# Kernel tuning notes

Measured on AMD Instinct MI355X. Metric: run time of the kernel, lower is better.

## Reference

```python
import math
import jax, jax.numpy as jnp
from jax import lax
import numpy as np

D_MODEL = 1024
BATCH = 8
SEQ = 4096
DEPTH = 2
DEC_BATCH = 16
DEC_SEQ = 2048

N_MEM = 256
EPS = 1e-6
NEG_INF = -1e30
DIL_GROUPS = ((128, 1), (512, 4), (2048, 16))
N_DIL = 3
DIL_HEADS = 4
DIL_HEAD_DIM = 128
DIL_WIDTH = N_DIL * DIL_HEADS * DIL_HEAD_DIM
DIL_OUT = DIL_HEADS * DIL_HEAD_DIM
MLA_HEADS = 8
MLA_Q_LORA = 384
MLA_KV_LORA = 256
MLA_NOPE = 64
MLA_ROPE = 32
MLA_QK = MLA_NOPE + MLA_ROPE
MLA_V = 64
MLA_OUT = MLA_HEADS * MLA_V
ROPE_THETA = 10000.0
Q_BLOCK = 128
MEM_HEADS = 4
MEM_HEAD_DIM = 128
MEM_WIDTH = MEM_HEADS * MEM_HEAD_DIM
N_BRANCH = 3
BRANCH_WIDTH = 512
D_FF = 4 * D_MODEL
IN_SPLITS = (DIL_WIDTH, DIL_WIDTH, DIL_WIDTH, MLA_Q_LORA, MLA_KV_LORA, MLA_ROPE, MEM_WIDTH, N_BRANCH * D_MODEL)
D_IN = 3 * DIL_WIDTH + MLA_Q_LORA + MLA_KV_LORA + MLA_ROPE + MEM_WIDTH + N_BRANCH * D_MODEL


def rmsnorm(x, g):
    xf = x.astype(jnp.float32)
    r = lax.rsqrt(jnp.mean(xf * xf, axis=-1, keepdims=True) + EPS)
    return (xf * r).astype(x.dtype) * g


def alibi_slopes():
    n = N_DIL * DIL_HEADS
    s = np.array([2.0 ** (-8.0 * (k + 1) / n) for k in range(n)], dtype=np.float32)
    return jnp.asarray(s.reshape(N_DIL, DIL_HEADS))


def split_cols(z):
    outs, off = [], 0
    for w in IN_SPLITS:
        outs.append(z[..., off:off + w])
        off += w
    return outs


def rope(x, S):
    half = MLA_ROPE // 2
    inv = ROPE_THETA ** (-jnp.arange(half, dtype=jnp.float32) * 2.0 / MLA_ROPE)
    ang = jnp.arange(S, dtype=jnp.float32)[:, None] * inv[None, :]
    c = jnp.cos(ang)[None, :, None, :].astype(x.dtype)
    s = jnp.sin(ang)[None, :, None, :].astype(x.dtype)
    x1, x2 = x[..., :half], x[..., half:]
    return jnp.concatenate([x1 * c - x2 * s, x1 * s + x2 * c], axis=-1)


def dilated_group(q, k, v, slopes, window, dilation):
    B, S, H, Dh = q.shape
    R = window // (2 * dilation)
    L = S // dilation
    nb = -(-L // R)
    Lp = nb * R

    def by_residue(t):
        t = t.reshape(B, L, dilation, H, Dh).transpose(0, 2, 1, 3, 4)
        return jnp.pad(t, ((0, 0), (0, 0), (0, Lp - L), (0, 0), (0, 0)))

    def windows(t):
        t = jnp.pad(by_residue(t), ((0, 0), (0, 0), (R, R), (0, 0), (0, 0)))
        t = t.reshape(B, dilation, nb + 2, R, H, Dh)
        return jnp.concatenate([t[:, :, :-2], t[:, :, 1:-1], t[:, :, 2:]], axis=3)

    qs = by_residue(q).reshape(B, dilation, nb, R, H, Dh)
    ks = windows(k)
    vs = windows(v)
    s = jnp.einsum('bgnqhd,bgnkhd->bghnqk', qs, ks).astype(jnp.float32) / math.sqrt(Dh)
    a = jnp.arange(R)[:, None]
    c = jnp.arange(3 * R)[None, :]
    rel = c - R - a
    ku = jnp.arange(nb)[:, None, None] * R - R + c[None]
    mask = (jnp.abs(rel)[None] <= R) & (ku >= 0) & (ku < L)
    dist = (jnp.abs(rel) * dilation).astype(jnp.float32)
    bias = -slopes.astype(jnp.float32)[:, None, None, None] * dist[None, None]
    s = jnp.where(mask, s + bias, NEG_INF)
    m = jnp.max(s, axis=-1, keepdims=True)
    p = jnp.exp(s - m)
    den = jnp.sum(p, axis=-1, keepdims=True)
    o = jnp.einsum('bghnqk,bgnkhd->bgnqhd', p.astype(v.dtype), vs).astype(jnp.float32)
    o = o / den[..., 0].transpose(0, 1, 3, 4, 2)[..., None]
    lse = (m + jnp.log(den))[..., 0].transpose(0, 1, 3, 4, 2)
    o = o.reshape(B, dilation, Lp, H, Dh)[:, :, :L].transpose(0, 2, 1, 3, 4).reshape(B, S, H, Dh)
    lse = lse.reshape(B, dilation, Lp, H)[:, :, :L].transpose(0, 2, 1, 3).reshape(B, S, H)
    return o, lse


def dilated_attention(q, k, v, q_g, k_g):
    B, S, _ = q.shape
    shp = (B, S, N_DIL, DIL_HEADS, DIL_HEAD_DIM)
    q = rmsnorm(q.reshape(shp), q_g)
    k = rmsnorm(k.reshape(shp), k_g)
    v = v.reshape(shp)
    slopes = alibi_slopes()
    outs, lses = [], []
    for g, (win, dil) in enumerate(DIL_GROUPS):
        o, l = dilated_group(q[:, :, g], k[:, :, g], v[:, :, g], slopes[g], win, dil)
        outs.append(o)
        lses.append(l)
    w = jax.nn.softmax(jnp.stack(lses, 0), axis=0)
    o = jnp.sum(w[..., None] * jnp.stack(outs, 0), axis=0)
    return o.reshape(B, S, DIL_OUT).astype(q.dtype)


def mla_attention(c_q, c_kv, k_rope, q_a_g, kv_a_g, w_q_b, w_kv_b, q_g, k_g):
    B, S, _ = c_q.shape
    q = (rmsnorm(c_q, q_a_g) @ w_q_b).reshape(B, S, MLA_HEADS, MLA_QK)
    kv = (rmsnorm(c_kv, kv_a_g) @ w_kv_b).reshape(B, S, MLA_HEADS, MLA_NOPE + MLA_V)
    k_nope, v = kv[..., :MLA_NOPE], kv[..., MLA_NOPE:]
    k = jnp.concatenate([k_nope, jnp.broadcast_to(k_rope[:, :, None, :], (B, S, MLA_HEADS, MLA_ROPE))], -1)
    q = rmsnorm(q, q_g)
    k = rmsnorm(k, k_g)
    q = jnp.concatenate([q[..., :MLA_NOPE], rope(q[..., MLA_NOPE:], S)], -1)
    k = jnp.concatenate([k[..., :MLA_NOPE], rope(k[..., MLA_NOPE:], S)], -1)
    scale = 1.0 / math.sqrt(MLA_QK)
    nq = S // Q_BLOCK
    qb = q.reshape(B, nq, Q_BLOCK, MLA_HEADS, MLA_QK).transpose(1, 0, 2, 3, 4)

    def block(qi):
        s = jnp.einsum('bqhd,bkhd->bhqk', qi, k).astype(jnp.float32) * scale
        p = jax.nn.softmax(s, axis=-1).astype(v.dtype)
        return jnp.einsum('bhqk,bkhd->bqhd', p, v)

    o = lax.map(block, qb)
    return o.transpose(1, 0, 2, 3, 4).reshape(B, S, MLA_OUT)


def memory_attention(q, mem, mem_g, w_mem_kv, q_g, k_g):
    B, S, _ = q.shape
    M = mem.shape[1]
    kv = rmsnorm(mem, mem_g) @ w_mem_kv
    k = rmsnorm(kv[..., :MEM_WIDTH].reshape(B, M, MEM_HEADS, MEM_HEAD_DIM), k_g)
    v = kv[..., MEM_WIDTH:].reshape(B, M, MEM_HEADS, MEM_HEAD_DIM)
    q = rmsnorm(q.reshape(B, S, MEM_HEADS, MEM_HEAD_DIM), q_g)
    s = jnp.einsum('bshd,bmhd->bhsm', q, k).astype(jnp.float32) / math.sqrt(MEM_HEAD_DIM)
    p = jax.nn.softmax(s, axis=-1).astype(v.dtype)
    return jnp.einsum('bhsm,bmhd->bshd', p, v).reshape(B, S, MEM_WIDTH)


def encoder_layer(x, mem, l, mix_norm, w_in, dil_q_norm, dil_k_norm, mla_q_a_norm, mla_kv_a_norm,
                  w_mla_q_b, w_mla_kv_b, mla_q_norm, mla_k_norm, mem_norm, w_mem_kv, mem_q_norm,
                  mem_k_norm, w_branch, w_out, ffn_norm, w_ff1, w_ff2):
    B, S, _ = x.shape
    h = rmsnorm(x, mix_norm[l])
    z = h @ w_in[l]
    dq, dk, dv, c_q, c_kv, k_rope, mq, gl = split_cols(z)
    a = dilated_attention(dq, dk, dv, dil_q_norm[l], dil_k_norm[l])
    b = mla_attention(c_q, c_kv, k_rope, mla_q_a_norm[l], mla_kv_a_norm[l], w_mla_q_b[l], w_mla_kv_b[l],
                      mla_q_norm[l], mla_k_norm[l])
    m = memory_attention(mq, mem, mem_norm[l], w_mem_kv[l], mem_q_norm[l], mem_k_norm[l])
    br = jnp.stack([a, b, m], axis=2)
    proj = jnp.einsum('bsnc,ncd->bsnd', br, w_branch[l])
    gates = jax.nn.sigmoid(gl.reshape(B, S, N_BRANCH, D_MODEL))
    x = x + jnp.sum(gates * proj, axis=2) @ w_out[l]
    h2 = rmsnorm(x, ffn_norm[l])
    x = x + jnp.square(jax.nn.relu(h2 @ w_ff1[l])) @ w_ff2[l]
    return x


def setup_inputs(seed: int = 0) -> dict:
    key = jax.random.key(seed)
    ks = jax.random.split(key, 24)
    f32 = jnp.float32

    def w(k, shape, fan_in):
        return jax.random.normal(k, shape, f32) * (fan_in ** -0.5)

    def gain(k, shape):
        return 1.0 + 0.02 * jax.random.normal(k, shape, f32)

    return {
        "x_prompt": jax.random.normal(ks[0], (BATCH, SEQ, D_MODEL), f32),
        "x_sample": jax.random.normal(ks[1], (DEC_BATCH, DEC_SEQ, D_MODEL), f32),
        "mem_prompt": jax.random.normal(ks[2], (BATCH, N_MEM, D_MODEL), f32),
        "mem_sample": jax.random.normal(ks[3], (DEC_BATCH, N_MEM, D_MODEL), f32),
        "mix_norm": gain(ks[4], (DEPTH, D_MODEL)),
        "w_in": w(ks[5], (DEPTH, D_MODEL, D_IN), D_MODEL),
        "dil_q_norm": gain(ks[6], (DEPTH, N_DIL, DIL_HEADS, DIL_HEAD_DIM)),
        "dil_k_norm": gain(ks[7], (DEPTH, N_DIL, DIL_HEADS, DIL_HEAD_DIM)),
        "mla_q_a_norm": gain(ks[8], (DEPTH, MLA_Q_LORA)),
        "mla_kv_a_norm": gain(ks[9], (DEPTH, MLA_KV_LORA)),
        "w_mla_q_b": w(ks[10], (DEPTH, MLA_Q_LORA, MLA_HEADS * MLA_QK), MLA_Q_LORA),
        "w_mla_kv_b": w(ks[11], (DEPTH, MLA_KV_LORA, MLA_HEADS * (MLA_NOPE + MLA_V)), MLA_KV_LORA),
        "mla_q_norm": gain(ks[12], (DEPTH, MLA_QK)),
        "mla_k_norm": gain(ks[13], (DEPTH, MLA_QK)),
        "mem_norm": gain(ks[14], (DEPTH, D_MODEL)),
        "w_mem_kv": w(ks[15], (DEPTH, D_MODEL, 2 * MEM_WIDTH), D_MODEL),
        "mem_q_norm": gain(ks[16], (DEPTH, MEM_HEAD_DIM)),
        "mem_k_norm": gain(ks[17], (DEPTH, MEM_HEAD_DIM)),
        "w_branch": w(ks[18], (DEPTH, N_BRANCH, BRANCH_WIDTH, D_MODEL), BRANCH_WIDTH),
        "w_out": w(ks[19], (DEPTH, D_MODEL, D_MODEL), D_MODEL),
        "ffn_norm": gain(ks[20], (DEPTH, D_MODEL)),
        "w_ff1": w(ks[21], (DEPTH, D_MODEL, D_FF), D_MODEL),
        "w_ff2": w(ks[22], (DEPTH, D_FF, D_MODEL), D_FF),
    }


def reference(x_prompt, x_sample, mem_prompt, mem_sample, mix_norm, w_in, dil_q_norm, dil_k_norm,
              mla_q_a_norm, mla_kv_a_norm, w_mla_q_b, w_mla_kv_b, mla_q_norm, mla_k_norm, mem_norm,
              w_mem_kv, mem_q_norm, mem_k_norm, w_branch, w_out, ffn_norm, w_ff1, w_ff2):
    yp = x_prompt
    ys = x_sample
    for l in range(DEPTH):
        yp = encoder_layer(yp, mem_prompt, l, mix_norm, w_in, dil_q_norm, dil_k_norm, mla_q_a_norm,
                           mla_kv_a_norm, w_mla_q_b, w_mla_kv_b, mla_q_norm, mla_k_norm, mem_norm,
                           w_mem_kv, mem_q_norm, mem_k_norm, w_branch, w_out, ffn_norm, w_ff1, w_ff2)
        ys = encoder_layer(ys, mem_sample, l, mix_norm, w_in, dil_q_norm, dil_k_norm, mla_q_a_norm,
                           mla_kv_a_norm, w_mla_q_b, w_mla_kv_b, mla_q_norm, mla_k_norm, mem_norm,
                           w_mem_kv, mem_q_norm, mem_k_norm, w_branch, w_out, ffn_norm, w_ff1, w_ff2)
    return (yp, ys)
```

## Files before the change

### kernel.hip

```cpp
#include <hip/hip_runtime.h>
#include <hip/hip_cooperative_groups.h>
#include <cstdio>
#include <cstdint>
namespace cg = cooperative_groups;

#ifndef MULTI_LAUNCH
#define MULTI_LAUNCH 0
#endif

typedef unsigned short u16;
using bf16x8 = __attribute__((ext_vector_type(8))) short;
using f32x16 = __attribute__((ext_vector_type(16))) float;
using f32x4  = __attribute__((ext_vector_type(4))) float;
using u32x4  = __attribute__((ext_vector_type(4))) unsigned;
using u32x2  = __attribute__((ext_vector_type(2))) unsigned;
typedef __bf16 bf2_t __attribute__((ext_vector_type(2)));
typedef float f2_t __attribute__((ext_vector_type(2)));
#define DI __device__ __forceinline__
#define GAS __attribute__((address_space(1)))
#define MFMA(a, b, c) __builtin_amdgcn_mfma_f32_32x32x16_bf16((a), (b), (c), 0, 0, 0)

constexpr int DM = 1024, DIN = 8864, DINP = 8960, DFF = 4096;
constexpr int CT = 16384;
constexpr int NCHUNK = 4;
// ... 475 lines not shown
  const int tid = TID(), row = tid >> 1, half = tid & 1;
  const int lt = m0 + row; const int S = ck.S; const int t = lt & (S - 1);
  f32x16 acc[2][2]; zero_acc(acc);
  float v[8];
  if (ni < 8) {
    const int h = ni;
    gemm_main_bf<true, 6>((const u16*)(p.ws + OFF_CQ) + (size_t)m0 * 384, 384, (const u16*)(p.ws + OFF_WQB + l * SZ_WQB) + (size_t)h * 128 * 384, acc, smem, rinv_s);
    acc_to_cs(acc, Cs);
    const float rinv = rinv_s[row]; const float* gain = (const float*)(p.ws + OFF_GAINS) + GN_MQ + l * 96;
    float ssq = 0.f;
    if (half == 0) {
#pragma unroll
      for (int c8 = 0; c8 < 8; ++c8) { cs_ld8(Cs, row, c8 * 8, v);
#pragma unroll
        for (int j = 0; j < 8; ++j) ssq += v[j] * v[j]; }
    } else {
#pragma unroll
      for (int c8 = 0; c8 < 4; ++c8) { cs_ld8(Cs, row, 64 + c8 * 8, v);
#pragma unroll
        for (int j = 0; j < 8; ++j) ssq += v[j] * v[j]; }
    }
    ssq *= rinv * rinv; ssq += __shfl_xor(ssq, 1);
    const float rn = rsqrtf(ssq * (1.f / 96.f) + EPS) * rinv * QS96;
    u16* dst = (u16*)(p.ws + OFF_QM) + (size_t)lt * 768 + h * 96;
    if (half == 0) {
#pragma unroll
      for (int c8 = 0; c8 < 8; ++c8) { cs_ld8(Cs, row, c8 * 8, v);
#pragma unroll
        for (int j = 0; j < 8; ++j) v[j] = v[j] * rn * gain[c8 * 8 + j];
        st8(dst + c8 * 8, v); }
    } else {
      float x[32];
#pragma unroll
      for (int c8 = 0; c8 < 4; ++c8) { cs_ld8(Cs, row, 64 + c8 * 8, v);
#pragma unroll
        for (int j = 0; j < 8; ++j) x[c8 * 8 + j] = v[j] * rn * gain[64 + c8 * 8 + j]; }
      rope32(x, t);
#pragma unroll
      for (int c8 = 0; c8 < 4; ++c8) {
#pragma unroll
        for (int j = 0; j < 8; ++j) v[j] = x[c8 * 8 + j];
        st8(dst + 64 + c8 * 8, v); }
    }
  } else {
    const int h = ni - 8;
    gemm_main_bf<true, 4>((const u16*)(p.ws + OFF_CKV) + (size_t)m0 * 256, 256, (const u16*)(p.ws + OFF_WKVB + l * SZ_WKVB) + (size_t)h * 128 * 256, acc, smem, rinv_s);
    acc_to_cs(acc, Cs);
    const float rinv = rinv_s[row]; const float* gain = (const float*)(p.ws + OFF_GAINS) + GN_MK + l * 96;
    float ssq = 0.f; float x[32];
    if (half == 0) {
#pragma unroll
      for (int c8 = 0; c8 < 8; ++c8) { cs_ld8(Cs, row, c8 * 8, v);
#pragma unroll
        for (int j = 0; j < 8; ++j) ssq += v[j] * v[j]; }
      ssq *= rinv * rinv;
    } else {
      const u16* kr = (const u16*)(p.ws + OFF_KR) + (size_t)lt * 32;
#pragma unroll
      for (int c8 = 0; c8 < 4; ++c8) { const u32x4 u = *(const u32x4*)(kr + c8 * 8); unpack8(u, v);
#pragma unroll
        for (int j = 0; j < 8; ++j) { x[c8 * 8 + j] = v[j]; ssq += v[j] * v[j]; } }
    }
    ssq += __shfl_xor(ssq, 1);
    const float rn = rsqrtf(ssq * (1.f / 96.f) + EPS);
    u16* dst = (u16*)(p.ws + OFF_KM) + (size_t)lt * 768 + h * 96;
    if (half == 0) {
      const float rr = rn * rinv;
#pragma unroll
      for (int c8 = 0; c8 < 8; ++c8) { cs_ld8(Cs, row, c8 * 8, v);
#pragma unroll
        for (int j = 0; j < 8; ++j) v[j] = v[j] * rr * gain[c8 * 8 + j];
        st8(dst + c8 * 8, v); }
    } else {
#pragma unroll
      for (int e = 0; e < 32; ++e) x[e] = x[e] * rn * gain[64 + e];
      rope32(x, t);
#pragma unroll
      for (int c8 = 0; c8 < 4; ++c8) {
#pragma unroll
        for (int j = 0; j < 8; ++j) v[j] = x[c8 * 8 + j];
        st8(dst + 64 + c8 * 8, v); }
    }
    const int col = tid & 63, c0 = tid >> 6; const int blk = m0 >> ck.sshift, t0 = m0 & (S - 1);
    u16* dstb = (u16*)(p.ws + OFF_VMT) + ((size_t)(blk * 8 + h) * 64 + col) * S + t0;
#pragma unroll
    for (int i = 0; i < 4; ++i) {
      const int cid = c0 + 4 * i;
#pragma unroll
      for (int j = 0; j < 8; ++j) { const int lrow = cid * 8 + j; v[j] = Cs[lrow * CSL + 64 + col] * rinv_s[lrow]; }
      st8(dstb + cid * 8, v);
    }
  }
}

DI float xhalf_max(float x) { const auto rr = __builtin_amdgcn_permlane32_swap(__float_as_uint(x), __float_as_uint(x), false, false); return fmaxf(__uint_as_float(rr[0]), __uint_as_float(rr[1])); }
DI float xhalf_sum(float x) { const auto rr = __builtin_amdgcn_permlane32_swap(__float_as_uint(x), __float_as_uint(x), false, false); return __uint_as_float(rr[0]) + __uint_as_float(rr[1]); }

template <int DQK, int DV, bool BAND>
DI void attn_block(const u16* __restrict__ Q, int ldq, const u16* __restrict__ Kp, int ldk, const u16* __restrict__ Vt, int ldv,
                   int nkeys, int q0, float bias_step, u16* __restrict__ O, int ostride, float* __restrict__ LSE, int lsestride, char* smem) {
  constexpr int KLD = DQK + 8, VLD = 68, ND0 = DQK / 16, NCB = DV / 32;
  constexpr int KCPR = DQK / 8, KCH = 64 * KCPR / 256, VCH = DV * 8 / 256;
  const int tid = TID(), lane = tid & 63, w = tid >> 6, r32 = lane & 31, hi = lane >> 5;
  u16* Ks = (u16*)smem; u16* Vs = (u16*)(smem + 17408); float* sc = (float*)(smem + 34816) + w * 64;
  const int qw0 = q0 + w * 32, qi = qw0 + r32;
  bf16x8 qf[ND0];
#pragma unroll
  for (int d0 = 0; d0 < ND0; ++d0) qf[d0] = *(const bf16x8*)(Q + (size_t)(w * 32 + r32) * ldq + d0 * 16 + hi * 8);
  f32x16 o[NCB];
#pragma unroll
  for (int cb = 0; cb < NCB; ++cb)
#pragma unroll
    for (int r = 0; r < 16; ++r) o[cb][r] = 0.f;
  float m_run = -INFINITY, l_run = 0.f;
  int kt_lo = 0, kt_hi = nkeys >> 6;
  if (BAND) { kt_lo = max(0, (q0 >> 6) - 1); kt_hi = min(nkeys >> 6, (q0 >> 6) + 3); }
  u32x4 kreg[KCH], vreg[VCH];
#define ALOAD(kt) do { \
    _Pragma("unroll") for (int i = 0; i < KCH; ++i) { const int cid = tid + 256 * i, row = cid / KCPR, c8 = cid - row * KCPR; kreg[i] = *(const u32x4*)(Kp + (size_t)((kt) * 64 + row) * ldk + c8 * 8); } \
    _Pragma("unroll") for (int i = 0; i < VCH; ++i) { const int cid = tid + 256 * i, row = cid >> 3, c8 = cid & 7; vreg[i] = *(const u32x4*)(Vt + (size_t)row * ldv + (kt) * 64 + c8 * 8); } } while (0)
  constexpr bool PREF = true;
  if (PREF) ALOAD(kt_lo);
  for (int kt = kt_lo; kt < kt_hi; ++kt) {
    __syncthreads();
    if (!PREF) ALOAD(kt);
#pragma unroll
    for (int i = 0; i < KCH; ++i) { const int cid = tid + 256 * i, row = cid / KCPR, c8 = cid - row * KCPR; *(u32x4*)&Ks[row * KLD + c8 * 8] = kreg[i]; }
#pragma unroll
    for (int i = 0; i < VCH; ++i) { const int cid = tid + 256 * i, row = cid >> 3, c8 = cid & 7;
      *(u32x2*)&Vs[row * VLD + c8 * 8] = u32x2{vreg[i][0], vreg[i][1]}; *(u32x2*)&Vs[row * VLD + c8 * 8 + 4] = u32x2{vreg[i][2], vreg[i][3]}; }
    __syncthreads();
    if (PREF && kt + 1 < kt_hi) ALOAD(kt + 1);
    if constexpr (DQK < 128) {
      f32x16 p0, p1;
#pragma unroll
      for (int r = 0; r < 16; ++r) { p0[r] = 0.f; p1[r] = 0.f; }
      __builtin_amdgcn_s_setprio(1);
#pragma unroll
      for (int d0 = 0; d0 < ND0; ++d0) {
        const bf16x8 k0f = *(const bf16x8*)&Ks[r32 * KLD + d0 * 16 + hi * 8];
        const bf16x8 k1f = *(const bf16x8*)&Ks[(32 + r32) * KLD + d0 * 16 + hi * 8];
        p0 = MFMA(k0f, qf[d0], p0); p1 = MFMA(k1f, qf[d0], p1);
      }
      __builtin_amdgcn_s_setprio(0);
      float mx = fmaxf(p0[0], p1[0]);
#pragma unroll
      for (int r = 1; r < 16; ++r) mx = fmaxf(mx, fmaxf(p0[r], p1[r]));
      mx = xhalf_max(mx);
      if (__builtin_amdgcn_ballot_w64(mx > m_run + 8.f) != 0ull) {
        const float m_new = fmaxf(m_run, mx); const float m_use = (m_new == -INFINITY) ? 0.f : m_new;
        const float alpha = __builtin_amdgcn_exp2f(m_run - m_use);
        l_run *= alpha; m_run = m_new;
        if (hi == 0) sc[r32] = alpha;
        __builtin_amdgcn_fence(__ATOMIC_RELEASE, "wavefront");
        __builtin_amdgcn_wave_barrier();
#pragma unroll
        for (int g4 = 0; g4 < 4; ++g4) { const f32x4 a4 = *(const f32x4*)&sc[8 * g4 + 4 * hi];
#pragma unroll
          for (int cb = 0; cb < NCB; ++cb)
#pragma unroll
            for (int j = 0; j < 4; ++j) o[cb][4 * g4 + j] *= a4[j]; }
        __builtin_amdgcn_wave_barrier();
      }
      const float m_ref = (m_run == -INFINITY) ? 0.f : m_run;
      float rs0 = 0.f, rs1 = 0.f;
#pragma unroll
      for (int r = 0; r < 16; ++r) { const float e0 = __builtin_amdgcn_exp2f(p0[r] - m_ref), e1 = __builtin_amdgcn_exp2f(p1[r] - m_ref); p0[r] = e0; p1[r] = e1; rs0 += e0; rs1 += e1; }
      l_run += xhalf_sum(rs0 + rs1);
      __builtin_amdgcn_s_setprio(1);
#pragma unroll
      for (int s = 0; s < 2; ++s) {
        const u32x4 pu0 = {pk2(p0[8 * s], p0[8 * s + 1]), pk2(p0[8 * s + 2], p0[8 * s + 3]), pk2(p0[8 * s + 4], p0[8 * s + 5]), pk2(p0[8 * s + 6], p0[8 * s + 7])};
        const u32x4 pu1 = {pk2(p1[8 * s], p1[8 * s + 1]), pk2(p1[8 * s + 2], p1[8 * s + 3]), pk2(p1[8 * s + 4], p1[8 * s + 5]), pk2(p1[8 * s + 6], p1[8 * s + 7])};
#pragma unroll
        for (int cb = 0; cb < NCB; ++cb) {
          const u32x2 lo0 = *(const u32x2*)&Vs[(cb * 32 + r32) * VLD + 16 * s + 4 * hi];
          const u32x2 hi0 = *(const u32x2*)&Vs[(cb * 32 + r32) * VLD + 16 * s + 4 * hi + 8];
          const u32x4 v0 = {lo0[0], lo0[1], hi0[0], hi0[1]};
          o[cb] = MFMA(__builtin_bit_cast(bf16x8, pu0), __builtin_bit_cast(bf16x8, v0), o[cb]);
        }
#pragma unroll
        for (int cb = 0; cb < NCB; ++cb) {
          const u32x2 lo1 = *(const u32x2*)&Vs[(cb * 32 + r32) * VLD + 32 + 16 * s + 4 * hi];
          const u32x2 hi1 = *(const u32x2*)&Vs[(cb * 32 + r32) * VLD + 32 + 16 * s + 4 * hi + 8];
          const u32x4 v1 = {lo1[0], lo1[1], hi1[0], hi1[1]};
          o[cb] = MFMA(__builtin_bit_cast(bf16x8, pu1), __builtin_bit_cast(bf16x8, v1), o[cb]);
        }
      }
      __builtin_amdgcn_s_setprio(0);
    } else
#pragma unroll 1
    for (int sub = 0; sub < 2; ++sub) {
      const int k0 = kt * 64 + sub * 32;
      if (BAND) { if (k0 > qw0 + 95 || k0 + 31 < qw0 - 64) continue; }
      f32x16 pacc;
#pragma unroll
      for (int r = 0; r < 16; ++r) pacc[r] = 0.f;
#pragma unroll
      for (int d0 = 0; d0 < ND0; ++d0) { const bf16x8 kf = *(const bf16x8*)&Ks[(sub * 32 + r32) * KLD + d0 * 16 + hi * 8]; pacc = MFMA(kf, qf[d0], pacc); }
      float mx = -INFINITY;
      if (BAND) {
#pragma unroll
        for (int r = 0; r < 16; ++r) { const int rel = k0 + crow(r, hi) - qi; const int a = rel < 0 ? -rel : rel;
          const float s = (a <= 64) ? pacc[r] - bias_step * (float)a : -INFINITY; pacc[r] = s; mx = fmaxf(mx, s); }
      } else {
#pragma unroll
        for (int r = 0; r < 16; ++r) mx = fmaxf(mx, pacc[r]);
      }
      mx = xhalf_max(mx);
      if (__builtin_amdgcn_ballot_w64(mx > m_run + 8.f) != 0ull) {
        const float m_new = fmaxf(m_run, mx); const float m_use = (m_new == -INFINITY) ? 0.f : m_new;
        const float alpha = __builtin_amdgcn_exp2f(m_run - m_use);
        l_run *= alpha; m_run = m_new;
        if (hi == 0) sc[r32] = alpha;
        __builtin_amdgcn_fence(__ATOMIC_RELEASE, "wavefront");
        __builtin_amdgcn_wave_barrier();
#pragma unroll
        for (int g4 = 0; g4 < 4; ++g4) { const f32x4 a4 = *(const f32x4*)&sc[8 * g4 + 4 * hi];
#pragma unroll
          for (int cb = 0; cb < NCB; ++cb)
#pragma unroll
            for (int j = 0; j < 4; ++j) o[cb][4 * g4 + j] *= a4[j]; }
        __builtin_amdgcn_wave_barrier();
      }
      const float m_ref = (m_run == -INFINITY) ? 0.f : m_run;
      float rs = 0.f;
#pragma unroll
      for (int r = 0; r < 16; ++r) { const float pe = __builtin_amdgcn_exp2f(pacc[r] - m_ref); pacc[r] = pe; rs += pe; }
      l_run += xhalf_sum(rs);
#pragma unroll
      for (int s = 0; s < 2; ++s) {
        const u32x4 pu = {pk2(pacc[8 * s], pacc[8 * s + 1]), pk2(pacc[8 * s + 2], pacc[8 * s + 3]), pk2(pacc[8 * s + 4], pacc[8 * s + 5]), pk2(pacc[8 * s + 6], pacc[8 * s + 7])};
        const bf16x8 pa = __builtin_bit_cast(bf16x8, pu);
#pragma unroll
        for (int cb = 0; cb < NCB; ++cb) {
          const u32x2 lo = *(const u32x2*)&Vs[(cb * 32 + r32) * VLD + sub * 32 + 16 * s + 4 * hi];
          const u32x2 h8 = *(const u32x2*)&Vs[(cb * 32 + r32) * VLD + sub * 32 + 16 * s + 4 * hi + 8];
          const u32x4 vu = {lo[0], lo[1], h8[0], h8[1]};
          o[cb] = MFMA(pa, __builtin_bit_cast(bf16x8, vu), o[cb]);
        }
      }
    }
  }
#undef ALOAD
  if (hi == 0) sc[32 + r32] = l_run;
  __builtin_amdgcn_fence(__ATOMIC_RELEASE, "wavefront");
  __builtin_amdgcn_wave_barrier();
#pragma unroll
  for (int g4 = 0; g4 < 4; ++g4) {
    const f32x4 l4 = *(const f32x4*)&sc[32 + 8 * g4 + 4 * hi];
#pragma unroll
    for (int j = 0; j < 4; ++j) {
      const float inv = 1.f / l4[j]; const int r = 4 * g4 + j; const int qrow = w * 32 + crow(r, hi);
#pragma unroll
      for (int cb = 0; cb < NCB; ++cb) {
        const unsigned pb = pk2(o[cb][r] * inv, 0.f);
        O[(size_t)qrow * ostride + cb * 32 + r32] = (u16)(pb & 0xffffu);
      }
    }
  }
  __builtin_amdgcn_wave_barrier();
  if (LSE != nullptr && hi == 0) LSE[(size_t)(w * 32 + r32) * lsestride] = (m_run + __builtin_amdgcn_logf(l_run)) * LN2;
}

DI void item_attn(const Params& p, int l, const Chunk& ck, int it, char* smem) {
  const int S = ck.S;
  if (it < 8 * MTN) {
    static_assert(8 * MTN == 1024, "MLA item swizzle assumes 1024 items");
    const int rnd = it >> 9, x = it & 7, jj = (it & 511) >> 3; const int qs = ck.sshift - 7, ppx = 64 >> qs;
    const int bh = rnd * (8 * ppx) + x * ppx + (jj >> qs), qblk = jj & ((1 << qs) - 1);
    const int h = bh & 7, bl = bh >> 3; const int t0 = qblk * 128, lt0 = bl * S + t0;
    const u16* Q = (const u16*)(p.ws + OFF_QM) + (size_t)lt0 * 768 + h * 96;
    const u16* K = (const u16*)(p.ws + OFF_KM) + (size_t)(bl * S) * 768 + h * 96;
    const u16* Vt = (const u16*)(p.ws + OFF_VMT) + ((size_t)(bl * 8 + h) * 64) * S;
    u16* O = (u16*)(p.ws + OFF_BR) + (size_t)(1 * CT + lt0) * 512 + h * 64;
    (void)t0;
    attn_block<96, 64, false>(Q, 768, K, 768, Vt, S, S, t0, 0.f, O, 512, nullptr, 0, smem);
  } else if (it < 20 * MTN) {
    const int j = it - 8 * MTN; const int x = j & 7, kk = j >> 3; const int qb = x * 16 + (kk & 15), gh = kk >> 4; const int g = gh >> 2, h = gh & 3;
    const int dsh = 2 * g, d = 1 << dsh, Lg = S >> dsh;
    const int prow0 = qb * 128; const int bl = prow0 >> ck.sshift, pp0 = prow0 & (S - 1); const int r = pp0 / Lg, u0 = pp0 - r * Lg;
    const u16* Q = (const u16*)(p.ws + OFF_QD) + ((size_t)(g * CT + bl * S + r * Lg + u0)) * 512 + h * 128;
    const u16* K = (const u16*)(p.ws + OFF_KD) + ((size_t)(g * CT + bl * S + r * Lg)) * 512 + h * 128;
    const u16* Vt = (const u16*)(p.ws + OFF_VDT) + ((size_t)((g * ck.nb + bl) * 4 + h) * 128) * S + r * Lg;
    const float slope = __builtin_amdgcn_exp2f(-8.f * (float)(g * 4 + h + 1) / 12.f);
    const size_t tokrow = (size_t)g * CT + bl * S + (size_t)u0 * d + r;
    u16* O = (u16*)(p.ws + OFF_AO) + tokrow * 512 + h * 128;
    float* LSE = (float*)(p.ws + OFF_LSE) + tokrow * 4 + h;
    attn_block<128, 128, true>(Q, 512, K, 512, Vt, S, Lg, u0, slope * (float)d * LOG2E, O, d * 512, LSE, d * 4, smem);
  } else {
    const int j = it - 20 * MTN; const int x = j & 7, kk = j >> 3; const int qb = x * 16 + (kk & 15), h = kk >> 4; const int lt0 = qb * 128; const int bl = lt0 >> ck.sshift;
    const int gb = ck.mb0 + bl;
    const u16* Q = (const u16*)(p.ws + OFF_MQ) + (size_t)lt0 * 512 + h * 128;
    const u16* K = (const u16*)(p.ws + OFF_KMEM + l * SZ_KMEM) + (size_t)(gb * 256) * 512 + h * 128;
    const u16* Vt = (const u16*)(p.ws + OFF_VMEMT + l * SZ_KMEM) + ((size_t)(gb * 4 + h) * 128) * 256;
    u16* O = (u16*)(p.ws + OFF_BR) + (size_t)(2 * CT + lt0) * 512 + h * 128;
    attn_block<128, 128, false>(Q, 512, K, 512, Vt, 256, 256, 0, 0.f, O, 512, nullptr, 0, smem);
  }
}

DI void phase_merge(const Params& p) {
  const int gsz = gridDim.x * 256;
  const u16* AO = (const u16*)(p.ws + OFF_AO); const float* LSE = (const float*)(p.ws + OFF_LSE); u16* BR0 = (u16*)(p.ws + OFF_BR);
  constexpr int U = 4;
  for (int i0 = BID() * 256 + TID(); i0 < CT * 64; i0 += gsz * U) {
    float l0[U], l1[U], l2[U]; u32x4 ra[U], rb[U], rc[U];
#pragma unroll
    for (int u = 0; u < U; ++u) {
      const int i = i0 + u * gsz; const bool ok = i < CT * 64; const int ii = ok ? i : i0;
      const int lt = ii >> 6, c8 = ii & 63, h = c8 >> 4;
      l0[u] = LSE[(size_t)(0 * CT + lt) * 4 + h]; l1[u] = LSE[(size_t)(1 * CT + lt) * 4 + h]; l2[u] = LSE[(size_t)(2 * CT + lt) * 4 + h];
      ra[u] = *(const u32x4*)(AO + (size_t)(0 * CT + lt) * 512 + c8 * 8);
      rb[u] = *(const u32x4*)(AO + (size_t)(1 * CT + lt) * 512 + c8 * 8);
      rc[u] = *(const u32x4*)(AO + (size_t)(2 * CT + lt) * 512 + c8 * 8);
    }
#pragma unroll
    for (int u = 0; u < U; ++u) {
      const int i = i0 + u * gsz; if (i >= CT * 64) break;
      const int lt = i >> 6, c8 = i & 63;
      const float mx = fmaxf(l0[u], fmaxf(l1[u], l2[u]));
      float w0 = __expf(l0[u] - mx), w1 = __expf(l1[u] - mx), w2 = __expf(l2[u] - mx); const float inv = 1.f / (w0 + w1 + w2); w0 *= inv; w1 *= inv; w2 *= inv;
      float a[8], b[8], c[8], o[8];
      unpack8(ra[u], a); unpack8(rb[u], b); unpack8(rc[u], c);
#pragma unroll
      for (int j = 0; j < 8; ++j) o[j] = w0 * a[j] + w1 * b[j] + w2 * c[j];
      st8(BR0 + (size_t)lt * 512 + c8 * 8, o);
    }
  }
}

DI void tile_branch(const Params& p, int l, int tile, char* smem) {
  float* Cs = (float*)smem;
  const int tid = TID(), lane = tid & 63, w = tid >> 6, wm = w >> 1, wn = w & 1, r32 = lane & 31, hi = lane >> 5;
  const int mi = tile & (MTN - 1), ni = tile >> MTS; const int m0 = mi * 128, n0 = ni * 128;
  unsigned upk[2][2][8];
#pragma unroll
  for (int a = 0; a < 2; ++a)
#pragma unroll
    for (int b = 0; b < 2; ++b)
#pragma unroll
      for (int i = 0; i < 8; ++i) upk[a][b][i] = 0u;
  float* rinv_s = (float*)(smem + SMEM_CS);
  { const RowSS rss = rowss_load((const float*)(p.ws + OFF_PSIN), m0); rowss_finish(rss, rinv_s); }
#pragma unroll 1
  for (int br = 0; br < 3; ++br) {
    unsigned gpk[2][2][8];
    {
      f32x16 accg[2][2]; zero_acc(accg);
      gemm_main_bf<false, 16>((const u16*)(p.ws + OFF_XB) + (size_t)m0 * 1024, 1024,
                              (const u16*)(p.ws + OFF_WIN + l * SZ_WIN) + (size_t)(5760 + br * 1024 + n0) * 1024, accg, smem, nullptr);
      __syncthreads();
#pragma unroll
      for (int mt = 0; mt < 2; ++mt)
#pragma unroll
        for (int g4 = 0; g4 < 4; ++g4) {
          const f32x4 r4 = *(const f32x4*)&rinv_s[wm * 64 + mt * 32 + 8 * g4 + 4 * hi];
#pragma unroll
          for (int nt = 0; nt < 2; ++nt) {
            const float s0 = 1.f / (1.f + __expf(-accg[mt][nt][4 * g4 + 0] * r4[0])), s1 = 1.f / (1.f + __expf(-accg[mt][nt][4 * g4 + 1] * r4[1]));
            const float s2 = 1.f / (1.f + __expf(-accg[mt][nt][4 * g4 + 2] * r4[2])), s3 = 1.f / (1.f + __expf(-accg[mt][nt][4 * g4 + 3] * r4[3]));
            gpk[mt][nt][2 * g4] = pk2(s0, s1); gpk[mt][nt][2 * g4 + 1] = pk2(s2, s3);
          }
        }
    }
    f32x16 acc[2][2]; zero_acc(acc);
    gemm_main_bf<false, 8>((const u16*)(p.ws + OFF_BR) + (size_t)(br * CT + m0) * 512, 512,
                            (const u16*)(p.ws + OFF_WBR + (l * 3 + br) * SZ_WBR) + (size_t)n0 * 512, acc, smem, nullptr);
#pragma unroll
    for (int mt = 0; mt < 2; ++mt)
#pragma unroll
      for (int nt = 0; nt < 2; ++nt)
#pragma unroll
        for (int i = 0; i < 8; ++i) {
          const float g0 = __uint_as_float(gpk[mt][nt][i] << 16), g1 = __uint_as_float(gpk[mt][nt][i] & 0xffff0000u);
          const float a = __uint_as_float(upk[mt][nt][i] << 16) + g0 * acc[mt][nt][2 * i];
          const float b = __uint_as_float(upk[mt][nt][i] & 0xffff0000u) + g1 * acc[mt][nt][2 * i + 1];
          upk[mt][nt][i] = pk2(a, b);
        }
  }
  __syncthreads();
#pragma unroll
  for (int mt = 0; mt < 2; ++mt)
#pragma unroll
    for (int nt = 0; nt < 2; ++nt)
#pragma unroll
      for (int i = 0; i < 8; ++i) {
        const int cc = wn * 64 + nt * 32 + r32;
        Cs[(wm * 64 + mt * 32 + crow(2 * i, hi)) * CSL + cc] = __uint_as_float(upk[mt][nt][i] << 16);
        Cs[(wm * 64 + mt * 32 + crow(2 * i + 1, hi)) * CSL + cc] = __uint_as_float(upk[mt][nt][i] & 0xffff0000u);
      }
  __syncthreads();
  const int row = tid >> 1, half = tid & 1; float v[8];
  u16* dst = (u16*)(p.ws + OFF_U) + (size_t)(m0 + row) * 1024 + n0 + half * 64;
#pragma unroll
  for (int c8 = 0; c8 < 8; ++c8) { cs_ld8(Cs, row, half * 64 + c8 * 8, v); st8(dst + c8 * 8, v); }
}

DI void outproj_ptrs(const Params& p, int l, int tile, const u16*& Ap, const u16*& Wt) {
  const int mi = tile & (MTN - 1), ni = tile >> MTS;
  Ap = (const u16*)(p.ws + OFF_U) + (size_t)(mi * 128) * 1024; Wt = (const u16*)(p.ws + OFF_WOUT + l * SZ_WOUT) + (size_t)(ni * 128) * 1024;
}
DI void tile_outproj(const Params& p, int l, const Chunk& ck, int tile, int next, PF& pf, char* smem) {
  float* Cs = (float*)smem;
  const int tid = TID(); const int mi = tile & (MTN - 1), ni = tile >> MTS; const int m0 = mi * 128, n0 = ni * 128;
  f32x16 acc[2][2]; zero_acc(acc);
  { const u16* Ap; const u16* Wt; outproj_ptrs(p, l, tile, Ap, Wt); gemm_run<16>(pf, Ap, 1024, Wt, acc, smem); }
  if (next >= 0) { const u16* An; const u16* Wn; outproj_ptrs(p, l, next, An, Wn); gemm_issue(pf, An, 1024, Wn, 1024); }
  acc_to_cs(acc, Cs);
  const int row = tid >> 1, half = tid & 1; float ssq = 0.f;
  u16* xb = (u16*)(p.ws + OFF_XB) + (size_t)(m0 + row) * 1024 + n0 + half * 64;
#pragma unroll
  for (int c8 = 0; c8 < 8; ++c8) {
    float v[8], x[8]; cs_ld8(Cs, row, half * 64 + c8 * 8, v); unpack8(*(const u32x4*)(xb + c8 * 8), x);
#pragma unroll
    for (int j = 0; j < 8; ++j) { v[j] += x[j]; ssq += v[j] * v[j]; }
    *(u32x4*)(xb + c8 * 8) = pack8(v);
  }
  ((float*)(p.ws + OFF_PSMID))[(size_t)(m0 + row) * 16 + ni * 2 + half] = ssq;
}

DI void ffn1_ptrs(const Params& p, int l, int tile, const u16*& Ap, const u16*& Wt) {
  const int mi = tile & (MTN - 1), ni = tile >> MTS;
  Ap = (const u16*)(p.ws + OFF_XB) + (size_t)(mi * 128) * 1024; Wt = (const u16*)(p.ws + OFF_WFF1 + l * SZ_WFF1) + (size_t)(ni * 128) * 1024;
}
DI void tile_ffn1(const Params& p, int l, const Chunk& ck, int tile, int next, PF& pf, char* smem) {
  float* Cs = (float*)smem; float* rinv_s = (float*)(smem + SMEM_CS);
  const int tid = TID(); const int mi = tile & (MTN - 1), ni = tile >> MTS; const int m0 = mi * 128, n0 = ni * 128;
  f32x16 acc[2][2]; zero_acc(acc);
  const RowSS rss = rowss_load((const float*)(p.ws + OFF_PSMID), m0);
  { const u16* Ap; const u16* Wt; ffn1_ptrs(p, l, tile, Ap, Wt); gemm_run<16>(pf, Ap, 1024, Wt, acc, smem); }
  if (next >= 0) { const u16* An; const u16* Wn; ffn1_ptrs(p, l, next, An, Wn); gemm_issue(pf, An, 1024, Wn, 1024); }
  rowss_finish(rss, rinv_s);
  acc_to_cs(acc, Cs);
  const int row = tid >> 1, half = tid & 1; const float rinv = rinv_s[row]; float v[8];
  u16* dst = (u16*)(p.ws + OFF_H) + (size_t)(m0 + row) * 4096 + n0 + half * 64;
#pragma unroll
  for (int c8 = 0; c8 < 8; ++c8) { cs_ld8(Cs, row, half * 64 + c8 * 8, v);
#pragma unroll
    for (int j = 0; j < 8; ++j) { const float r = fmaxf(v[j] * rinv, 0.f); v[j] = r * r; }
    st8(dst + c8 * 8, v); }
}

DI void tile_ffn2(const Params& p, int l, const Chunk& ck, int tile, char* smem) {
  float* Cs = (float*)smem;
  const int tid = TID(); const int mi = tile & (MTN - 1), ni = tile >> MTS; const int m0 = mi * 128, n0 = ni * 128;
  f32x16 acc[2][2]; zero_acc(acc);
  gemm_main_bf<false, 64>((const u16*)(p.ws + OFF_H) + (size_t)m0 * 4096, 4096, (const u16*)(p.ws + OFF_WFF2 + l * SZ_WFF2) + (size_t)n0 * 4096, acc, smem, nullptr);
  acc_to_cs(acc, Cs);
  const int row = tid >> 1, half = tid & 1; float ssq = 0.f;
  float* xd = p.out + (size_t)(ck.tok0 + m0 + row) * 1024 + n0 + half * 64;
  u16* xb = (u16*)(p.ws + OFF_XB) + (size_t)(m0 + row) * 1024 + n0 + half * 64;
#pragma unroll
  for (int c8 = 0; c8 < 8; ++c8) {
    float v[8], x[8]; cs_ld8(Cs, row, half * 64 + c8 * 8, v); unpack8(*(const u32x4*)(xb + c8 * 8), x);
#pragma unroll
    for (int j = 0; j < 8; ++j) { v[j] += x[j]; ssq += v[j] * v[j]; }
    if (l == 0) *(u32x4*)(xb + c8 * 8) = pack8(v);
    else { *(f32x4*)(xd + c8 * 8) = f32x4{v[0], v[1], v[2], v[3]}; *(f32x4*)(xd + c8 * 8 + 4) = f32x4{v[4], v[5], v[6], v[7]}; }
  }
  if (l == 0) ((float*)(p.ws + OFF_PSIN))[(size_t)(m0 + row) * 16 + ni * 2 + half] = ssq;
}


DI void phase_convert(const Params& p, const Chunk& ck) {
  const float* xsrc = chunk_xsrc(p, 0, ck);
  u16* xb = (u16*)(p.ws + OFF_XB); float* ps = (float*)(p.ws + OFF_PSIN);
  const int tid = TID(), lane = tid & 63, w = tid >> 6;
  const int nw = gridDim.x * 4;
  for (int row0 = BID() * 4 + w; row0 < CT; row0 += nw * 2) {
    f32x4 a[2][2], b[2][2];
#pragma unroll
    for (int u = 0; u < 2; ++u) {
      const int row = (row0 + u * nw < CT) ? row0 + u * nw : row0;
#pragma unroll
      for (int i = 0; i < 2; ++i) { const int c = (lane + 64 * i) * 8; a[u][i] = *(const f32x4*)(xsrc + (size_t)row * 1024 + c); b[u][i] = *(const f32x4*)(xsrc + (size_t)row * 1024 + c + 4); }
    }
#pragma unroll
    for (int u = 0; u < 2; ++u) {
      const int row = row0 + u * nw; if (row >= CT) break;
      float ss = 0.f;
#pragma unroll
      for (int i = 0; i < 2; ++i) {
        const int c = (lane + 64 * i) * 8; const f32x4 x = a[u][i], y = b[u][i];
        ss += x[0] * x[0] + x[1] * x[1] + x[2] * x[2] + x[3] * x[3] + y[0] * y[0] + y[1] * y[1] + y[2] * y[2] + y[3] * y[3];
        *(u32x4*)(xb + (size_t)row * 1024 + c) = u32x4{pk2(x[0], x[1]), pk2(x[2], x[3]), pk2(y[0], y[1]), pk2(y[2], y[3])};
      }
#pragma unroll
      for (int o = 32; o >= 1; o >>= 1) ss += __shfl_xor(ss, o);
      if (lane < 16) ps[(size_t)row * 16 + lane] = (lane == 0) ? ss : 0.f;
    }
  }
}

#define XB_TMO      128
#define XB_XCNT(j)  (256  + 64 * (j))
#define XB_XSUB(j)  (1280 + 64 * (j))
#define XB_XGEN(j)  (2304 + 64 * (j))
#define XB_TOP      3328
#define XB_TOPGEN   3392
#define XCD_BAR_WORDS 3456
#define XB_SPIN_CAP (1u << 22)
#define LAS __attribute__((address_space(3)))
DI unsigned xb_ld(unsigned* p)              { return __hip_atomic_load(p, __ATOMIC_RELAXED, __HIP_MEMORY_SCOPE_AGENT); }
DI unsigned xb_add(unsigned* p, unsigned v) { return __hip_atomic_fetch_add(p, v, __ATOMIC_RELAXED, __HIP_MEMORY_SCOPE_AGENT); }
DI unsigned xb_xcc_id() { return (unsigned)__builtin_amdgcn_s_getreg((3 << 11) | 20) & 0xFu; }
#define XB_SPIN(cond, bar) do { unsigned _sp = 0; while (cond) { __builtin_amdgcn_s_sleep(1); \
    if ((++_sp & 255u) == 0u) { if (xb_ld(&(bar)[XB_TMO])) break; if (_sp > XB_SPIN_CAP) { atomicAdd(&(bar)[XB_TMO], 1u); break; } } } } while (0)
struct XcdBarrier { unsigned* bar; unsigned x; volatile LAS unsigned* st; };
DI XcdBarrier xcd_barrier_post(unsigned* bar, volatile LAS unsigned* st) {
  XcdBarrier b; b.bar = bar; b.x = xb_xcc_id(); b.st = st;
  if (threadIdx.x == 0) (void)xb_add(&bar[XB_XCNT(b.x)], 1u);
  return b;
}
DI void xcd_barrier_complete(unsigned* bar, unsigned x, unsigned& nloc, unsigned& nx) {
  const unsigned G = gridDim.x * gridDim.y * gridDim.z;
  unsigned sum, cnt, mine, sp = 0u;
  for (;;) {
    sum = 0u; cnt = 0u; mine = 0u;
#pragma unroll
    for (unsigned j = 0; j < 16; ++j) { const unsigned c = xb_ld(&bar[XB_XCNT(j)]); sum += c; cnt += (c > 0u) ? 1u : 0u; mine = (j == x) ? c : mine; }
    if (sum == G) break;
    __builtin_amdgcn_s_sleep(1);
    if ((++sp & 255u) == 0u) { if (xb_ld(&bar[XB_TMO])) break; if (sp > XB_SPIN_CAP) { atomicAdd(&bar[XB_TMO], 1u); break; } }
  }
  nloc = mine > 0u ? mine : 1u; nx = cnt > 0u ? cnt : 1u;
}
DI void xcd_barrier(const XcdBarrier& b) {
  asm volatile("s_waitcnt vmcnt(0)" ::: "memory");
  __syncthreads();
  if (threadIdx.x == 0) {
    unsigned* bar = b.bar;
    __builtin_amdgcn_s_waitcnt(0);
    unsigned nloc = b.st[0], nx = b.st[1];
    if (nloc == 0u) { xcd_barrier_complete(bar, b.x, nloc, nx); b.st[0] = nloc; b.st[1] = nx; }
    const unsigned old = xb_add(&bar[XB_XSUB(b.x)], 1u);
    const unsigned gen = old / nloc;
    if (old + 1u == (gen + 1u) * nloc) {
      __builtin_amdgcn_fence(__ATOMIC_RELEASE, "agent");
      asm volatile("s_waitcnt vmcnt(0)" ::: "memory");
      const unsigned og = xb_add(&bar[XB_TOP], 1u);
      const unsigned tg = og / nx;
      if (og + 1u == (tg + 1u) * nx) xb_add(&bar[XB_TOPGEN], 1u);
      else XB_SPIN(xb_ld(&bar[XB_TOPGEN]) == tg, bar);
      __builtin_amdgcn_fence(__ATOMIC_ACQUIRE, "agent");
      xb_add(&bar[XB_XGEN(b.x)], 1u);
      asm volatile("s_waitcnt vmcnt(0)" ::: "memory");
    } else {
      XB_SPIN(xb_ld(&bar[XB_XGEN(b.x)]) == gen, bar);
      __builtin_amdgcn_fence(__ATOMIC_ACQUIRE, "agent");
      asm volatile("s_waitcnt vmcnt(0)" ::: "memory");
    }
  }
  __syncthreads();
}

enum { PH_PREP = 0, PH_MEMKV, PH_INPROJ, PH_MLAUP, PH_ATTN, PH_MERGE, PH_BRANCH, PH_OUTPROJ, PH_FFN1, PH_FFN2, PH_CONVERT };
DI void run_phase(const Params& p, int ph, int l, int c, char* smem) {
  const Chunk ck = make_chunk(c);
  switch (ph) {
    case PH_MEMKV: for (int t = BID(); t < 48 * 8; t += gridDim.x) tile_memkv(p, l, t, smem); break;
    case PH_INPROJ: {
      PF pf; int t = BID();
      if (t < MTN * 46) { const u16* A0; const u16* W0; inproj_ptrs(p, l, t, A0, W0); gemm_issue(pf, A0, 1024, W0, 1024); }
      for (; t < MTN * 46; t += gridDim.x) { const int tn = t + (int)gridDim.x; tile_inproj(p, l, ck, t, tn < MTN * 46 ? tn : -1, pf, smem); }
    } break;
    case PH_MLAUP: for (int t = BID(); t < MTN * 16; t += gridDim.x) tile_mla_up(p, l, ck, t, smem); break;
    case PH_ATTN: for (int t = BID(); t < 24 * MTN; t += gridDim.x) item_attn(p, l, ck, t, smem); break;
    case PH_MERGE: phase_merge(p); break;
    case PH_BRANCH: for (int t = BID(); t < MTN * 8; t += gridDim.x) tile_branch(p, l, t, smem); break;
    case PH_OUTPROJ: {
      PF pf; int t = BID();
      if (t < MTN * 8) { const u16* A0; const u16* W0; outproj_ptrs(p, l, t, A0, W0); gemm_issue(pf, A0, 1024, W0, 1024); }
      for (; t < MTN * 8; t += gridDim.x) { const int tn = t + (int)gridDim.x; tile_outproj(p, l, ck, t, tn < MTN * 8 ? tn : -1, pf, smem); }
    } break;
    case PH_FFN1: {
      PF pf; int t = BID();
      if (t < MTN * 32) { const u16* A0; const u16* W0; ffn1_ptrs(p, l, t, A0, W0); gemm_issue(pf, A0, 1024, W0, 1024); }
      for (; t < MTN * 32; t += gridDim.x) { const int tn = t + (int)gridDim.x; tile_ffn1(p, l, ck, t, tn < MTN * 32 ? tn : -1, pf, smem); }
    } break;
    case PH_CONVERT: phase_convert(p, ck); break;
    default: for (int t = BID(); t < MTN * 8; t += gridDim.x) tile_ffn2(p, l, ck, t, smem); break;
  }
}

__global__ void __launch_bounds__(256, 2) phase_kernel(Params p, int ph, int l, int c) {
  __shared__ __attribute__((aligned(16))) char smem[SMEM_BYTES];
  if (ph == PH_PREP) phase_prep(p, smem); else run_phase(p, ph, l, c, smem);
}

__global__ void __launch_bounds__(256, 2) mega_kernel(Params p) {
  __shared__ __attribute__((aligned(16))) char smem[SMEM_BYTES];
  __shared__ uint4 xb_words;
  cg::grid_group grid = cg::this_grid();
  if (threadIdx.x == 0) xb_words = make_uint4(0u, 0u, 0u, 0u);
  __syncthreads();
  const XcdBarrier xb = xcd_barrier_post((unsigned*)(p.ws + OFF_BAR), (volatile LAS unsigned*)&xb_words);
  phase_prep(p, smem);
  grid.sync();
#pragma unroll 1
  for (int step = 0; step < 2 + NCHUNK * 17; ++step) {
    int ph, l, c = 0;
    if (step < 2) { ph = PH_MEMKV; l = step; }
    else { const int s = step - 2; c = s / 17; const int r = s - c * 17; if (r == 0) { ph = PH_CONVERT; l = 0; } else { l = (r - 1) >> 3; ph = PH_INPROJ + ((r - 1) & 7); } }
    GAS const float* xp = (GAS const float*)p.x_prompt; GAS const float* xs = (GAS const float*)p.x_sample; GAS const float* mp = (GAS const float*)p.mem_prompt;
    GAS const float* ms = (GAS const float*)p.mem_sample; GAS float* po = (GAS float*)p.out; GAS char* pw = (GAS char*)p.ws;
    asm volatile("" : "+s"(xp), "+s"(xs), "+s"(mp), "+s"(ms), "+s"(po), "+s"(pw));
    Params q{};
    q.x_prompt = (const float*)xp; q.x_sample = (const float*)xs; q.mem_prompt = (const float*)mp; q.mem_sample = (const float*)ms; q.out = (float*)po; q.ws = (char*)pw;
    run_phase(q, ph, l, c, smem);
    xcd_barrier(xb);
  }
}

extern "C" void kernel_launch(void* const* d_in, const int* in_sizes, int n_in, void* d_out, int out_size, void* d_ws, size_t ws_size, hipStream_t stream) {
  if (n_in != 23 || ws_size < WS_END || out_size != 65536 * 1024) {
    fprintf(stderr, "kernel_launch: unexpected shapes: n_in %d out %d ws %zu (need %zu)\n", n_in, out_size, ws_size, (size_t)WS_END);
    return;
  }
  Params p{};
  const float** pf = (const float**)&p;
  for (int i = 0; i < 23; ++i) pf[i] = (const float*)d_in[i];
  p.out = (float*)d_out; p.ws = (char*)d_ws;
  static int grid = 0;
  if (grid == 0) {
    int dev = 0, cus = 0, per_cu = 0;
    hipGetDevice(&dev);
    hipDeviceGetAttribute(&cus, hipDeviceAttributeMultiprocessorCount, dev);
#if MULTI_LAUNCH
    hipOccupancyMaxActiveBlocksPerMultiprocessor(&per_cu, phase_kernel, 256, 0);
#else
    hipOccupancyMaxActiveBlocksPerMultiprocessor(&per_cu, mega_kernel, 256, 0);
#endif
    if (per_cu < 1) per_cu = 1;
    if (per_cu > 2) per_cu = 2;
    grid = cus * per_cu;
  }
#if MULTI_LAUNCH
  hipLaunchKernelGGL(phase_kernel, dim3(grid), dim3(256), 0, stream, p, (int)PH_PREP, 0, 0);
  for (int l = 0; l < 2; ++l) hipLaunchKernelGGL(phase_kernel, dim3(grid), dim3(256), 0, stream, p, (int)PH_MEMKV, l, 0);
  for (int c = 0; c < NCHUNK; ++c) {
    hipLaunchKernelGGL(phase_kernel, dim3(grid), dim3(256), 0, stream, p, (int)PH_CONVERT, 0, c);
    for (int l = 0; l < 2; ++l)
      for (int ph = PH_INPROJ; ph <= PH_FFN2; ++ph) hipLaunchKernelGGL(phase_kernel, dim3(grid), dim3(256), 0, stream, p, ph, l, c);
  }
#else
  hipMemsetAsync((char*)d_ws + OFF_BAR, 0, 16384, stream);
  void* args[] = {&p};
  hipError_t e = hipLaunchCooperativeKernel((void*)mega_kernel, dim3(grid), dim3(256), args, 0, stream);
  if (e != hipSuccess) fprintf(stderr, "cooperative launch failed: %s (grid %d)\n", hipGetErrorString(e), grid);
#endif
}
```

Before: 11.19 ms.

## Prefetch next FFN2 tile across tiles and simplify merge/convert loops

FFN2 now uses the same cross-tile prefetch pipeline (gemm_issue/gemm_run with a PF state) as the in-projection, out-projection and FFN1 phases. The first k-slices of the next tile's operands load while the current tile's epilogue runs. The merge and convert phases also drop their manual multi-row load batching (U=4 and 2) in favour of simple grid-stride loops, which reduces register pressure but exposes less memory-level parallelism. The net effect depends on whether the FFN2 overlap outweighs any loss in the two bandwidth-bound phases.

```diff
diff --git a/kernel.hip b/kernel.hip
--- a/kernel.hip
+++ b/kernel.hip
@@ -801,30 +801,18 @@
 DI void phase_merge(const Params& p) {
   const int gsz = gridDim.x * 256;
   const u16* AO = (const u16*)(p.ws + OFF_AO); const float* LSE = (const float*)(p.ws + OFF_LSE); u16* BR0 = (u16*)(p.ws + OFF_BR);
-  constexpr int U = 4;
-  for (int i0 = BID() * 256 + TID(); i0 < CT * 64; i0 += gsz * U) {
-    float l0[U], l1[U], l2[U]; u32x4 ra[U], rb[U], rc[U];
-#pragma unroll
-    for (int u = 0; u < U; ++u) {
-      const int i = i0 + u * gsz; const bool ok = i < CT * 64; const int ii = ok ? i : i0;
-      const int lt = ii >> 6, c8 = ii & 63, h = c8 >> 4;
-      l0[u] = LSE[(size_t)(0 * CT + lt) * 4 + h]; l1[u] = LSE[(size_t)(1 * CT + lt) * 4 + h]; l2[u] = LSE[(size_t)(2 * CT + lt) * 4 + h];
-      ra[u] = *(const u32x4*)(AO + (size_t)(0 * CT + lt) * 512 + c8 * 8);
-      rb[u] = *(const u32x4*)(AO + (size_t)(1 * CT + lt) * 512 + c8 * 8);
-      rc[u] = *(const u32x4*)(AO + (size_t)(2 * CT + lt) * 512 + c8 * 8);
-    }
-#pragma unroll
-    for (int u = 0; u < U; ++u) {
-      const int i = i0 + u * gsz; if (i >= CT * 64) break;
-      const int lt = i >> 6, c8 = i & 63;
-      const float mx = fmaxf(l0[u], fmaxf(l1[u], l2[u]));
-      float w0 = __expf(l0[u] - mx), w1 = __expf(l1[u] - mx), w2 = __expf(l2[u] - mx); const float inv = 1.f / (w0 + w1 + w2); w0 *= inv; w1 *= inv; w2 *= inv;
-      float a[8], b[8], c[8], o[8];
-      unpack8(ra[u], a); unpack8(rb[u], b); unpack8(rc[u], c);
-#pragma unroll
-      for (int j = 0; j < 8; ++j) o[j] = w0 * a[j] + w1 * b[j] + w2 * c[j];
-      st8(BR0 + (size_t)lt * 512 + c8 * 8, o);
-    }
+  for (int i = BID() * 256 + TID(); i < CT * 64; i += gsz) {
+    const int lt = i >> 6, c8 = i & 63, h = c8 >> 4;
+    const float l0 = LSE[(size_t)(0 * CT + lt) * 4 + h], l1 = LSE[(size_t)(1 * CT + lt) * 4 + h], l2 = LSE[(size_t)(2 * CT + lt) * 4 + h];
+    const float mx = fmaxf(l0, fmaxf(l1, l2));
+    float w0 = __expf(l0 - mx), w1 = __expf(l1 - mx), w2 = __expf(l2 - mx); const float inv = 1.f / (w0 + w1 + w2); w0 *= inv; w1 *= inv; w2 *= inv;
+    float a[8], b[8], c[8], o[8];
+    unpack8(*(const u32x4*)(AO + (size_t)(0 * CT + lt) * 512 + c8 * 8), a);
+    unpack8(*(const u32x4*)(AO + (size_t)(1 * CT + lt) * 512 + c8 * 8), b);
+    unpack8(*(const u32x4*)(AO + (size_t)(2 * CT + lt) * 512 + c8 * 8), c);
+#pragma unroll
+    for (int j = 0; j < 8; ++j) o[j] = w0 * a[j] + w1 * b[j] + w2 * c[j];
+    st8(BR0 + (size_t)lt * 512 + c8 * 8, o);
   }
 }
 
@@ -940,11 +928,16 @@
     st8(dst + c8 * 8, v); }
 }
 
-DI void tile_ffn2(const Params& p, int l, const Chunk& ck, int tile, char* smem) {
+DI void ffn2_ptrs(const Params& p, int l, int tile, const u16*& Ap, const u16*& Wt) {
+  const int mi = tile & (MTN - 1), ni = tile >> MTS;
+  Ap = (const u16*)(p.ws + OFF_H) + (size_t)(mi * 128) * 4096; Wt = (const u16*)(p.ws + OFF_WFF2 + l * SZ_WFF2) + (size_t)(ni * 128) * 4096;
+}
+DI void tile_ffn2(const Params& p, int l, const Chunk& ck, int tile, int next, PF& pf, char* smem) {
   float* Cs = (float*)smem;
   const int tid = TID(); const int mi = tile & (MTN - 1), ni = tile >> MTS; const int m0 = mi * 128, n0 = ni * 128;
   f32x16 acc[2][2]; zero_acc(acc);
-  gemm_main_bf<false, 64>((const u16*)(p.ws + OFF_H) + (size_t)m0 * 4096, 4096, (const u16*)(p.ws + OFF_WFF2 + l * SZ_WFF2) + (size_t)n0 * 4096, acc, smem, nullptr);
+  { const u16* Ap; const u16* Wt; ffn2_ptrs(p, l, tile, Ap, Wt); gemm_run<64>(pf, Ap, 4096, Wt, acc, smem); }
+  if (next >= 0) { const u16* An; const u16* Wn; ffn2_ptrs(p, l, next, An, Wn); gemm_issue(pf, An, 4096, Wn, 4096); }
   acc_to_cs(acc, Cs);
   const int row = tid >> 1, half = tid & 1; float ssq = 0.f;
   float* xd = p.out + (size_t)(ck.tok0 + m0 + row) * 1024 + n0 + half * 64;
@@ -965,29 +958,18 @@
   const float* xsrc = chunk_xsrc(p, 0, ck);
   u16* xb = (u16*)(p.ws + OFF_XB); float* ps = (float*)(p.ws + OFF_PSIN);
   const int tid = TID(), lane = tid & 63, w = tid >> 6;
-  const int nw = gridDim.x * 4;
-  for (int row0 = BID() * 4 + w; row0 < CT; row0 += nw * 2) {
-    f32x4 a[2][2], b[2][2];
-#pragma unroll
-    for (int u = 0; u < 2; ++u) {
-      const int row = (row0 + u * nw < CT) ? row0 + u * nw : row0;
-#pragma unroll
-      for (int i = 0; i < 2; ++i) { const int c = (lane + 64 * i) * 8; a[u][i] = *(const f32x4*)(xsrc + (size_t)row * 1024 + c); b[u][i] = *(const f32x4*)(xsrc + (size_t)row * 1024 + c + 4); }
-    }
-#pragma unroll
-    for (int u = 0; u < 2; ++u) {
-      const int row = row0 + u * nw; if (row >= CT) break;
-      float ss = 0.f;
-#pragma unroll
-      for (int i = 0; i < 2; ++i) {
-        const int c = (lane + 64 * i) * 8; const f32x4 x = a[u][i], y = b[u][i];
-        ss += x[0] * x[0] + x[1] * x[1] + x[2] * x[2] + x[3] * x[3] + y[0] * y[0] + y[1] * y[1] + y[2] * y[2] + y[3] * y[3];
-        *(u32x4*)(xb + (size_t)row * 1024 + c) = u32x4{pk2(x[0], x[1]), pk2(x[2], x[3]), pk2(y[0], y[1]), pk2(y[2], y[3])};
-      }
-#pragma unroll
-      for (int o = 32; o >= 1; o >>= 1) ss += __shfl_xor(ss, o);
-      if (lane < 16) ps[(size_t)row * 16 + lane] = (lane == 0) ? ss : 0.f;
-    }
+  for (int row = BID() * 4 + w; row < CT; row += gridDim.x * 4) {
+    float ss = 0.f;
+#pragma unroll
+    for (int i = 0; i < 2; ++i) {
+      const int c = (lane + 64 * i) * 8;
+      const f32x4 a = *(const f32x4*)(xsrc + (size_t)row * 1024 + c), b = *(const f32x4*)(xsrc + (size_t)row * 1024 + c + 4);
+      ss += a[0] * a[0] + a[1] * a[1] + a[2] * a[2] + a[3] * a[3] + b[0] * b[0] + b[1] * b[1] + b[2] * b[2] + b[3] * b[3];
+      *(u32x4*)(xb + (size_t)row * 1024 + c) = u32x4{pk2(a[0], a[1]), pk2(a[2], a[3]), pk2(b[0], b[1]), pk2(b[2], b[3])};
+    }
+#pragma unroll
+    for (int o = 32; o >= 1; o >>= 1) ss += __shfl_xor(ss, o);
+    if (lane < 16) ps[(size_t)row * 16 + lane] = (lane == 0) ? ss : 0.f;
   }
 }
 
@@ -1078,7 +1060,11 @@
       for (; t < MTN * 32; t += gridDim.x) { const int tn = t + (int)gridDim.x; tile_ffn1(p, l, ck, t, tn < MTN * 32 ? tn : -1, pf, smem); }
     } break;
     case PH_CONVERT: phase_convert(p, ck); break;
-    default: for (int t = BID(); t < MTN * 8; t += gridDim.x) tile_ffn2(p, l, ck, t, smem); break;
+    default: {
+      PF pf; int t = BID();
+      if (t < MTN * 8) { const u16* A0; const u16* W0; ffn2_ptrs(p, l, t, A0, W0); gemm_issue(pf, A0, 4096, W0, 4096); }
+      for (; t < MTN * 8; t += gridDim.x) { const int tn = t + (int)gridDim.x; tile_ffn2(p, l, ck, t, tn < MTN * 8 ? tn : -1, pf, smem); }
+    } break;
   }
 }
 
```

After: 11.16 ms. About the same (-0.2%).
